# Kernel tuning notes

Hardware: AMD Instinct MI355X
Metric: run time of the kernel (lower is better)

## Reference

```python
"""Hybrid decoder block: parallel gated merge (Griffin-style) of a causal multi-scale pooling mixer (PoolFormer-style) and an HGRN2 gated linear recurrence with state expansion, followed by a dense SwiGLU FFN.

Inputs:  x (BATCH, SEQ, D_MODEL) float32 plus per-layer parameters (leading DEPTH axis).
Output:  (BATCH, SEQ, D_MODEL), final RMSNorm applied.
"""
import jax, jax.numpy as jnp
from jax import lax

D_MODEL = 4096
BATCH = 1
SEQ = 8192
DEPTH = 1

EPS = 1e-6
POOL_WIDTH = D_MODEL // 2
POOL_WINDOWS = (2, 4, 8, 16)
N_POOL_GROUPS = len(POOL_WINDOWS)
POOL_GROUP = POOL_WIDTH // N_POOL_GROUPS
HGRN_WIDTH = D_MODEL // 2
HGRN_HEAD_DIM = 128
HGRN_HEADS = HGRN_WIDTH // HGRN_HEAD_DIM
CHUNK = 64
D_FF = -(-8 * D_MODEL // (3 * 256)) * 256
N_IN = POOL_WIDTH + 4 * HGRN_WIDTH + 2 * D_MODEL
SPLITS = (POOL_WIDTH,
          POOL_WIDTH + HGRN_WIDTH,
          POOL_WIDTH + 2 * HGRN_WIDTH,
          POOL_WIDTH + 3 * HGRN_WIDTH,
          POOL_WIDTH + 4 * HGRN_WIDTH,
          POOL_WIDTH + 4 * HGRN_WIDTH + D_MODEL)


def rms_norm(x, w):
    xf = x.astype(jnp.float32)
    y = xf * lax.rsqrt(jnp.mean(xf * xf, axis=-1, keepdims=True) + EPS)
    return (y * w.astype(jnp.float32)).astype(x.dtype)


def causal_multiscale_pool(z):
    """z: (B,T,POOL_WIDTH) -> (B,T,N_POOL_GROUPS,POOL_GROUP) float32.
    Group g: mean over trailing window POOL_WINDOWS[g] (positions max(0,t-w+1)..t, pad excluded) minus z_t."""
    B, T, _ = z.shape
    zf = z.astype(jnp.float32).reshape(B, T, N_POOL_GROUPS, POOL_GROUP)
    cs = jnp.concatenate([jnp.zeros((B, 1, N_POOL_GROUPS, POOL_GROUP), jnp.float32),
                          jnp.cumsum(zf, axis=1)], axis=1)
    t = jnp.arange(T)
    outs = []
    for gi, w in enumerate(POOL_WINDOWS):
        start = jnp.maximum(t + 1 - w, 0)
        window_sum = cs[:, 1:, gi] - cs[:, start, gi]
        count = (t + 1 - start).astype(jnp.float32)[None, :, None]
        outs.append(window_sum / count)
    pooled = jnp.stack(outs, axis=2)
    return pooled - zf


def hgrn2_chunkwise(q, k, v, log_f):
    """q,k,log_f: (B,T,H,DK); v: (B,T,H,DV), float32.
    S_t = diag(f_t) S_{t-1} + k_t v_t^T,  o_t = S_t^T q_t, with k_t = 1 - f_t. Returns (B,T,H,DV)."""
    B, T, H, DK = q.shape
    DV = v.shape[-1]
    n = T // CHUNK

    def to_chunks(a):
        return a.reshape(B, n, CHUNK, H, a.shape[-1]).transpose(1, 0, 3, 2, 4)

    qc, kc, vc, gc = to_chunks(q), to_chunks(k), to_chunks(v), to_chunks(log_f)
    causal = jnp.tril(jnp.ones((CHUNK, CHUNK), dtype=bool))[:, :, None]

    def step(S, inp):
        qb, kb, vb, gb = inp
        b = jnp.cumsum(gb, axis=2)
        diff = b[:, :, :, None, :] - b[:, :, None, :, :]
        decay = jnp.exp(jnp.where(causal, diff, -jnp.inf))
        scores = jnp.einsum('bhtk,bhtsk,bhsk->bhts', qb, decay, kb)
        o_intra = jnp.einsum('bhts,bhsv->bhtv', scores, vb)
        o_inter = jnp.einsum('bhtk,bhkv->bhtv', qb * jnp.exp(b), S)
        b_end = b[:, :, -1:, :]
        k_dec = kb * jnp.exp(b_end - b)
        S_new = jnp.exp(b_end[:, :, 0, :])[..., None] * S + jnp.einsum('bhsk,bhsv->bhkv', k_dec, vb)
        return S_new, o_intra + o_inter

    S0 = jnp.zeros((B, H, DK, DV), jnp.float32)
    _, ys = lax.scan(step, S0, (qc, kc, vc, gc))
    return ys.transpose(1, 0, 3, 2, 4).reshape(B, T, H, DV)


def setup_inputs(seed: int = 0) -> dict:
    key = jax.random.key(seed)
    ks = jax.random.split(key, 16)
    f32 = jnp.float32

    def dense(k, shape, fan_in):
        return jax.random.normal(k, shape, f32) * (fan_in ** -0.5)

    def gain(k, shape):
        return 1.0 + 0.02 * jax.random.normal(k, shape, f32)

    L = DEPTH
    return {
        "x": jax.random.normal(ks[0], (BATCH, SEQ, D_MODEL), f32),
        "g_mix": gain(ks[1], (L, D_MODEL)),
        "w_in": dense(ks[2], (L, D_MODEL, N_IN), D_MODEL),
        "w_pool_group": dense(ks[3], (L, N_POOL_GROUPS, POOL_GROUP, POOL_GROUP), POOL_GROUP),
        "pool_scale": gain(ks[4], (L, POOL_WIDTH)),
        "lb_param": 0.5 * jax.random.normal(ks[5], (L + 1, HGRN_WIDTH), f32),
        "hgrn_norm": gain(ks[6], (L, HGRN_WIDTH)),
        "w_up_pool": dense(ks[7], (L, POOL_WIDTH, D_MODEL), POOL_WIDTH),
        "w_up_hgrn": dense(ks[8], (L, HGRN_WIDTH, D_MODEL), HGRN_WIDTH),
        "w_out": dense(ks[9], (L, D_MODEL, D_MODEL), D_MODEL),
        "g_ffn": gain(ks[10], (L, D_MODEL)),
        "w_ffn_gate": dense(ks[11], (L, D_MODEL, D_FF), D_MODEL),
        "w_ffn_up": dense(ks[12], (L, D_MODEL, D_FF), D_MODEL),
        "w_ffn_down": dense(ks[13], (L, D_FF, D_MODEL), D_FF),
        "g_final": gain(ks[14], (D_MODEL,)),
    }


def reference(x, g_mix, w_in, w_pool_group, pool_scale, lb_param, hgrn_norm,
              w_up_pool, w_up_hgrn, w_out, g_ffn, w_ffn_gate, w_ffn_up, w_ffn_down, g_final):
    B, T, _ = x.shape
    f32 = jnp.float32
    lower_bounds = jnp.cumsum(jax.nn.softmax(lb_param.astype(f32), axis=0), axis=0)

    def heads(a):
        return a.reshape(B, T, HGRN_HEADS, HGRN_HEAD_DIM)

    h = x
    for l in range(DEPTH):
        u = rms_norm(h, g_mix[l])
        proj = u @ w_in[l]
        z_pool, q, f_logit, i_in, o_gate, gate_a, gate_b = jnp.split(proj, SPLITS, axis=-1)

        pooled = causal_multiscale_pool(z_pool).astype(x.dtype)
        y_pool = jnp.einsum('btng,nge->btne', pooled, w_pool_group[l])
        y_pool = (y_pool * pool_scale[l].reshape(N_POOL_GROUPS, POOL_GROUP)).reshape(B, T, POOL_WIDTH)

        lb = lower_bounds[l]
        f = lb + (1.0 - lb) * jax.nn.sigmoid(f_logit.astype(f32))
        k = 1.0 - f
        log_f = jnp.log(f)
        qh = jax.nn.silu(q.astype(f32))
        o = hgrn2_chunkwise(heads(qh), heads(k), heads(i_in.astype(f32)), heads(log_f))
        o = rms_norm(o, hgrn_norm[l].reshape(HGRN_HEADS, HGRN_HEAD_DIM))
        y_hgrn = (o.reshape(B, T, HGRN_WIDTH) * jax.nn.silu(o_gate.astype(f32))).astype(x.dtype)

        merged = (jax.nn.sigmoid(gate_a) * (y_pool @ w_up_pool[l])
                  + jax.nn.sigmoid(gate_b) * (y_hgrn @ w_up_hgrn[l]))
        h = h + merged @ w_out[l]

        v = rms_norm(h, g_ffn[l])
        h = h + (jax.nn.silu(v @ w_ffn_gate[l]) * (v @ w_ffn_up[l])) @ w_ffn_down[l]

    return rms_norm(h, g_final)
```

## Files before the change

kernel.hip:

```cpp
#include <hip/hip_runtime.h>
#include <cstdio>
#include <cstdint>

#ifndef PROBE_DUP
#define PROBE_DUP -1
#endif
#ifndef MK_N_LAUNCHES
#define MK_N_LAUNCHES 1
#endif

namespace pg8 {
#define PG8_LAS __attribute__((address_space(3)))
typedef unsigned short bf16_t;
typedef short bf16x8 __attribute__((ext_vector_type(8)));
typedef float f32x4 __attribute__((ext_vector_type(4)));
typedef unsigned u32x4 __attribute__((ext_vector_type(4)));
typedef unsigned u32x2 __attribute__((ext_vector_type(2)));
constexpr int BM = 256, BK = 64, HALF = 128, HTB = HALF * BK * 2  , STAGE_BYTES = 8 * HTB, NXCD = 8, WGM = 8;

__host__ __device__ __forceinline__ int lds_byte(int r, int c) { const int st = (r >> 4) * 2 + (c >> 5), rr = r & 15, cc = c & 31, ob = rr * 64 + cc * 2; return st * 1024 + (ob ^ (((ob >> 9) & 1) << 5)); }
__host__ __device__ __forceinline__ void stage_rc(int b, int& R, int& C) { const int st = b / 1024, sb = b % 1024, swz = sb ^ (((sb >> 9) & 1) << 5); R = (st >> 1) * 16 + swz / 64; C = (st & 1) * 32 + (swz % 64) / 2; }
__host__ __device__ __forceinline__ int perm32(int rho) { const int n = rho >> 4, i = rho & 15; return 8 * (i >> 2) + 4 * n + (i & 3); }

struct Unit { int pm, pn; };
struct Gemm { const bf16_t* A; const bf16_t* Bt; int M, N, K, lda, ldb, agrp_shift, agrp_stride; };

struct StaticOrder {
    int nM, nN, nwg, G, c;
    __host__ __device__ void init(int M, int N, int G_, int c_) { nM = M / BM; nN = N / BM; nwg = nM * nN; G = G_; c = c_; }
    __host__ __device__ bool next(int i, Unit& u) const {
        const long L = (long)i * G + c; if (L >= nwg) return false;
        int wgid = (int)L; { const int q = nwg / NXCD, r = nwg % NXCD, xcd = wgid % NXCD, off = wgid / NXCD; wgid = (xcd < r ? xcd * (q + 1) : r * (q + 1) + (xcd - r) * q) + off; }
        const int nig = WGM * nN, gid = wgid / nig, fm = gid * WGM, gsz = (nM - fm) < WGM ? (nM - fm) : WGM;
        u.pm = fm + ((wgid % nig) % gsz); u.pn = (wgid % nig) / gsz; return true;
    }
    __device__ __forceinline__ void a_ready(const Unit&) const {}
    __device__ __forceinline__ void done(const Unit&) const {}
};

__device__ __forceinline__ unsigned cvt_pk_bf16(float lo, float hi) { unsigned r; asm volatile("v_cvt_pk_bf16_f32 %0, %1, %2" : "=v"(r) : "v"(lo), "v"(hi)); return r; }
__device__ __forceinline__ float bf_lo(unsigned w) { return __uint_as_float(w << 16); }
__device__ __forceinline__ float bf_hi(unsigned w) { return __uint_as_float(w & 0xffff0000u); }
__device__ __forceinline__ float fsigmoid(float x) { return __builtin_amdgcn_rcpf(1.0f + __expf(-x)); }
__device__ __forceinline__ float fsilu(float x) { return x * fsigmoid(x); }

template <class Epi, class Sched, bool ALIGN_EPI = false, bool SP2 = false>
__device__ __forceinline__ void gemm_phase(PG8_LAS unsigned char* lds, const Gemm g, const Sched& S, const Epi& E) {
    const int tid = threadIdx.x, wid = __builtin_amdgcn_readfirstlane(tid >> 6), lane = tid & 63, wr = wid >> 2, wc = wid & 3, fr = lane & 15, fq = lane >> 4;
    const int K = g.K, nt = K / BK;
    unsigned voffA[2], voffB[2];
#pragma unroll
    for (int i = 0; i < 2; ++i) { int R, C; stage_rc(tid * 16 + i * 8192, R, C); const int Rb = Epi::PERM ? ((R & ~31) + perm32(R & 31)) : R;
        voffA[i] = (unsigned)(R * g.lda + C) * 2u; voffB[i] = (unsigned)(Rb * g.ldb + C) * 2u; }
    const size_t kstep = (size_t)(BK * 2);
    const size_t hstepA = (size_t)HALF * g.lda * 2, hstepB = (size_t)HALF * g.ldb * 2;
    const size_t tstepA = 2 * hstepA, tstepB = 2 * hstepB;
    const unsigned ldsw = (unsigned)wid * 1024u;
    const int aoff = lds_byte(wr * 64 + fr, fq * 8), boff = lds_byte(wc * 32 + fr, fq * 8);
// ... 87 lines not shown
                    for (int n = 0; n < 2; ++n) acc[a][b][m][n] = (f32x4){0.f, 0.f, 0.f, 0.f};
        cur = nxt; cA = nA; cB = nB; ++ui;
        if constexpr (ALIGN_EPI) { if (wr == 1) PG8_BAR; }
    }
    PG8_WAIT_V(0);
    if constexpr (!ALIGN_EPI) { if (wr == 0) PG8_BAR; }
    PG8_BAR;
#undef PG8_ABASE
#undef PG8_SA
#undef PG8_SB
#undef PG8_STAGE
#undef PG8_LDA
#undef PG8_LDB
#undef PG8_MMA
#undef PG8_WAIT_V
#undef PG8_WAIT_L
#undef PG8_BAR
#undef PG8_SCHED
}
}

constexpr int NWAVES = 8;
constexpr int T = 8192, D = 4096, PW = 2048, HW = 2048, NH = 16, HD = 128, DFF = 11008;
constexpr int NIN = PW + 4 * HW + 2 * D;
constexpr float EPS = 1e-6f;
constexpr int NPHASE = 11;
constexpr int N_LAUNCHES = MK_N_LAUNCHES;

constexpr size_t MiB = 1u << 20;
constexpr size_t WS_CTL = 0, CTL_ZERO_BYTES = 1 * MiB;
constexpr size_t WS_WIN = 1 * MiB;
constexpr size_t WS_WPG = WS_WIN + 144 * MiB;
constexpr size_t WS_WUP = WS_WPG + 2 * MiB;
constexpr size_t WS_WUH = WS_WUP + 16 * MiB;
constexpr size_t WS_WO = WS_WUH + 16 * MiB;
constexpr size_t WS_WGU = WS_WO + 32 * MiB;
constexpr size_t WS_WD = WS_WGU + 172 * MiB;
constexpr size_t WS_U = WS_WD + 86 * MiB;
constexpr size_t WS_PROJ = WS_U + 64 * MiB;
constexpr size_t WS_Z = WS_PROJ, WS_QS = WS_Z + 32 * MiB, WS_G = WS_QS + 32 * MiB, WS_KK = WS_G + 32 * MiB, WS_V = WS_KK + 32 * MiB, WS_OG = WS_V + 32 * MiB;
constexpr size_t WS_GA = WS_OG + 32 * MiB, WS_GB = WS_GA + 64 * MiB;
constexpr size_t WS_ACT = WS_PROJ;
constexpr size_t WS_P = WS_PROJ + 320 * MiB;
constexpr size_t WS_YP = WS_P + 32 * MiB, WS_YH = WS_YP + 32 * MiB;
constexpr size_t WS_H1B = WS_YH + 32 * MiB;
constexpr size_t WS_O = WS_H1B + 64 * MiB;
constexpr size_t WS_HU = WS_O, WS_HS = WS_O + 16 * MiB, WS_HD = WS_O + 32 * MiB;
constexpr size_t WS_SSQ1 = WS_O + 64 * MiB, WS_SSQ2 = WS_SSQ1 + 2 * MiB, WS_RS1 = WS_SSQ2 + 2 * MiB;
constexpr size_t WS_END = WS_RS1 + 1 * MiB;
static_assert(WS_ACT + (size_t)T * DFF * 2 <= WS_P, "ACT overlay fits the projection region");

constexpr int RING_OFF = 0, RING_BYTES = 131072;
constexpr int LDSCTL_OFF = RING_BYTES, MISC_OFF = LDSCTL_OFF + 320;
constexpr int LDS_BYTES = 147456;
static_assert(MISC_OFF + 128 <= LDS_BYTES, "LDS map");

#define GAS __attribute__((address_space(1)))
#define LAS __attribute__((address_space(3)))
typedef unsigned short bf16;
typedef unsigned v4u __attribute__((ext_vector_type(4)));
typedef unsigned v2u __attribute__((ext_vector_type(2)));
typedef float f32x4 __attribute__((ext_vector_type(4)));
typedef GAS unsigned gu32;
#define RLX_AGENT __ATOMIC_RELAXED, __HIP_MEMORY_SCOPE_AGENT
#define LDS_WAIT() asm volatile("s_waitcnt lgkmcnt(0)" ::: "memory")
#define VM_WAIT() asm volatile("s_waitcnt vmcnt(0)" ::: "memory")
__device__ __forceinline__ unsigned f2bf(float f) { unsigned u = __builtin_bit_cast(unsigned, f); return (u + 0x7fffu + ((u >> 16) & 1u)) >> 16; }
__device__ __forceinline__ unsigned pk2(float lo, float hi) { return f2bf(lo) | (f2bf(hi) << 16); }
__device__ __forceinline__ float bf2f(unsigned short b) { return __uint_as_float(((unsigned)b) << 16); }

#define XB_TMO      128
#define XB_XCNT(j)  (256  + 64 * (j))
#define XB_XSUB(j)  (1280 + 64 * (j))
#define XB_XGEN(j)  (2304 + 64 * (j))
#define XB_TOP      3328
#define XB_TOPGEN   3392
#define XCD_BAR_WORDS 3456
#define XB_SPIN_CAP (1u << 18)
__device__ __forceinline__ unsigned xb_ld(unsigned* p)              { return __hip_atomic_load(p, __ATOMIC_RELAXED, __HIP_MEMORY_SCOPE_AGENT); }
__device__ __forceinline__ unsigned xb_add(unsigned* p, unsigned v) { return __hip_atomic_fetch_add(p, v, __ATOMIC_RELAXED, __HIP_MEMORY_SCOPE_AGENT); }
__device__ __forceinline__ unsigned xb_xcc_id() { return (unsigned)__builtin_amdgcn_s_getreg((3 << 11) | 20) & 0xFu; }
#define XB_SPIN(cond, bar) do { unsigned _sp = 0; while (cond) { __builtin_amdgcn_s_sleep(1); \
    if ((++_sp & 255u) == 0u) { if (xb_ld(&(bar)[XB_TMO])) break; if (_sp > XB_SPIN_CAP) { atomicAdd(&(bar)[XB_TMO], 1u); break; } } } } while (0)
struct XcdBarrier { unsigned* bar; unsigned x; volatile LAS unsigned* st; };
__device__ __forceinline__ XcdBarrier xcd_barrier_post(unsigned* bar, volatile LAS unsigned* st) {
    XcdBarrier b; b.bar = bar; b.x = xb_xcc_id(); b.st = st;
    if (threadIdx.x == 0) (void)xb_add(&bar[XB_XCNT(b.x)], 1u);
    return b;
}
__device__ __forceinline__ void xcd_barrier_complete(unsigned* bar, unsigned x, unsigned& nloc, unsigned& nx) {
    const unsigned G = gridDim.x * gridDim.y * gridDim.z;
    unsigned sum, cnt, mine, sp = 0u;
    for (;;) {
        sum = 0u; cnt = 0u; mine = 0u;
#pragma unroll
        for (unsigned j = 0; j < 16; ++j) { const unsigned c = xb_ld(&bar[XB_XCNT(j)]); sum += c; cnt += (c > 0u) ? 1u : 0u; mine = (j == x) ? c : mine; }
        if (sum == G) break;
        __builtin_amdgcn_s_sleep(1);
        if ((++sp & 255u) == 0u) { if (xb_ld(&bar[XB_TMO])) break; if (sp > XB_SPIN_CAP) { atomicAdd(&bar[XB_TMO], 1u); break; } }
    }
    nloc = mine > 0u ? mine : 1u; nx = cnt > 0u ? cnt : 1u;
}
__device__ __forceinline__ void xcd_barrier(const XcdBarrier& b) {
    asm volatile("s_waitcnt vmcnt(0)" ::: "memory");
    __syncthreads();
    if (threadIdx.x == 0) {
        unsigned* bar = b.bar;
        __builtin_amdgcn_s_waitcnt(0);
// ... 109 lines not shown
                    v1[0] *= bf_lo(gw.z); v1[1] *= bf_hi(gw.z); v1[2] *= bf_lo(gw.w); v1[3] *= bf_hi(gw.w);
                    *(f32x4*)(X + ro + bj * HALF) = v0; *(f32x4*)(X + ro + bj * HALF + 4) = v1; } }
    }
};
struct EpiGateAddBf16 {
    static constexpr bool PERM = true;
    const float* X; const bf16* GT; bf16* O;
    __device__ __forceinline__ void operator()(const f32x4 (&acc)[2][2][4][2], const Unit& u, int wr, int wc, int fr, int fq) const {
        const int row0 = u.pm * BM + wr * 64 + fr, col0 = u.pn * BM + wc * 32 + 8 * fq;
#pragma unroll
        for (int ai = 0; ai < 2; ++ai)
#pragma unroll
            for (int m = 0; m < 4; ++m) { const size_t ro = (size_t)(row0 + ai * HALF + m * 16) * D + col0;
#pragma unroll
                for (int bj = 0; bj < 2; ++bj) { const pg8::u32x4 gw = *(const pg8::u32x4*)(GT + ro + bj * HALF);
                    const f32x4 x0 = *(const f32x4*)(X + ro + bj * HALF), x1 = *(const f32x4*)(X + ro + bj * HALF + 4);
                    f32x4 v0 = acc[ai][bj][m][0], v1 = acc[ai][bj][m][1];
                    v0[0] = x0[0] + v0[0] * bf_lo(gw.x); v0[1] = x0[1] + v0[1] * bf_hi(gw.x); v0[2] = x0[2] + v0[2] * bf_lo(gw.y); v0[3] = x0[3] + v0[3] * bf_hi(gw.y);
                    v1[0] = x1[0] + v1[0] * bf_lo(gw.z); v1[1] = x1[1] + v1[1] * bf_hi(gw.z); v1[2] = x1[2] + v1[2] * bf_lo(gw.w); v1[3] = x1[3] + v1[3] * bf_hi(gw.w);
                    pg8::u32x4 w; w.x = cvt_pk_bf16(v0[0], v0[1]); w.y = cvt_pk_bf16(v0[2], v0[3]); w.z = cvt_pk_bf16(v1[0], v1[1]); w.w = cvt_pk_bf16(v1[2], v1[3]);
                    *(pg8::u32x4*)(O + ro + bj * HALF) = w; } }
    }
};
template <bool WITH_HB> struct EpiResid {
    static constexpr bool PERM = true;
    const float* R; float* H; bf16* HB; const float* gain; float* SSQ;
    __device__ __forceinline__ void operator()(const f32x4 (&acc)[2][2][4][2], const Unit& u, int wr, int wc, int fr, int fq) const {
        const int row0 = u.pm * BM + wr * 64 + fr, col0 = u.pn * BM + wc * 32 + 8 * fq;
        f32x4 gv[2][2];
        if (WITH_HB) {
#pragma unroll
            for (int bj = 0; bj < 2; ++bj)
#pragma unroll
                for (int n = 0; n < 2; ++n) gv[bj][n] = *(const f32x4*)(gain + col0 + bj * HALF + 4 * n);
        }
#pragma unroll
        for (int ai = 0; ai < 2; ++ai)
#pragma unroll
            for (int m = 0; m < 4; ++m) { const int row = row0 + ai * HALF + m * 16; const size_t ro = (size_t)row * D + col0; float ss = 0.f;
#pragma unroll
                for (int bj = 0; bj < 2; ++bj) {
                    const f32x4 h0 = *(const f32x4*)(R + ro + bj * HALF) + acc[ai][bj][m][0], h1 = *(const f32x4*)(R + ro + bj * HALF + 4) + acc[ai][bj][m][1];
                    ss += (h0[0] * h0[0] + h0[1] * h0[1]) + (h0[2] * h0[2] + h0[3] * h0[3]) + (h1[0] * h1[0] + h1[1] * h1[1]) + (h1[2] * h1[2] + h1[3] * h1[3]);
                    *(f32x4*)(H + ro + bj * HALF) = h0; *(f32x4*)(H + ro + bj * HALF + 4) = h1;
                    if (WITH_HB) { const f32x4 a0 = h0 * gv[bj][0], a1 = h1 * gv[bj][1];
                        pg8::u32x4 w; w.x = cvt_pk_bf16(a0[0], a0[1]); w.y = cvt_pk_bf16(a0[2], a0[3]); w.z = cvt_pk_bf16(a1[0], a1[1]); w.w = cvt_pk_bf16(a1[2], a1[3]);
                        *(pg8::u32x4*)(HB + ro + bj * HALF) = w; }
                }
                ss += __shfl_xor(ss, 16); ss += __shfl_xor(ss, 32);
                if (fq == 0) SSQ[(size_t)(u.pn * 4 + wc) * T + row] = ss;
            }
    }
};
struct EpiSwiGLU {
    static constexpr bool PERM = true;
    bf16* O; const float* RS;
    __device__ __forceinline__ void operator()(const f32x4 (&acc)[2][2][4][2], const Unit& u, int wr, int wc, int fr, int fq) const {
        const int row0 = u.pm * BM + wr * 64 + fr, col0 = u.pn * HALF + wc * 32 + 8 * fq;
#pragma unroll
        for (int ai = 0; ai < 2; ++ai)
#pragma unroll
            for (int m = 0; m < 4; ++m) { const int row = row0 + ai * HALF + m * 16; const float r = RS[row];
                float o[8];
#pragma unroll
                for (int n = 0; n < 2; ++n)
#pragma unroll
                    for (int j = 0; j < 4; ++j) { const float gt = acc[ai][0][m][n][j] * r, up = acc[ai][1][m][n][j] * r; o[4 * n + j] = fsilu(gt) * up; }
                pg8::u32x4 w; w.x = cvt_pk_bf16(o[0], o[1]); w.y = cvt_pk_bf16(o[2], o[3]); w.z = cvt_pk_bf16(o[4], o[5]); w.w = cvt_pk_bf16(o[6], o[7]);
                *(pg8::u32x4*)(O + (size_t)row * DFF + col0) = w; }
    }
};

struct Frame {
    LAS unsigned char* lds;
    volatile LAS unsigned* MISC;
    gu32* ctl;
    int tid, lane, wave;
    int vcu, G;
};
__device__ __forceinline__ float wave_sum(float v) {
#pragma unroll
    for (int o = 1; o < 64; o <<= 1) v += __shfl_xor(v, o);
    return v;
}
__device__ __forceinline__ void p0_transpose_item(const float* W, int N, bf16* WT, int ldt, int rowmode, LAS float* scr, int kb, int nb, int lane) {
    const int k0 = 64 * kb, n0 = 32 * nb;
    const int lk = lane >> 3, ln = (lane & 7) * 4;
#pragma unroll
    for (int i = 0; i < 8; ++i) { const int kk = 8 * i + lk; const f32x4 v = *(const GAS f32x4*)(W + (size_t)(k0 + kk) * N + n0 + ln);
        scr[kk * 33 + ln] = v[0]; scr[kk * 33 + ln + 1] = v[1]; scr[kk * 33 + ln + 2] = v[2]; scr[kk * 33 + ln + 3] = v[3]; }
    LDS_WAIT(); asm volatile("" ::: "memory");
    const int c = lane & 7;
#pragma unroll
    for (int j = 0; j < 4; ++j) { const int n = (lane >> 3) + 8 * j; const LAS float* s = scr + (8 * c) * 33 + n;
        v4u o; o.x = pk2(s[0 * 33], s[1 * 33]); o.y = pk2(s[2 * 33], s[3 * 33]); o.z = pk2(s[4 * 33], s[5 * 33]); o.w = pk2(s[6 * 33], s[7 * 33]);
        const int ng = n0 + n; const int row = rowmode == 0 ? ng : ((ng >> 7) * 256 + (rowmode == 2 ? 128 : 0) + (ng & 127));
        *(GAS v4u*)(WT + (size_t)row * ldt + k0 + 8 * c) = o; }
    LDS_WAIT(); asm volatile("" ::: "memory");
}
__device__ __forceinline__ void p0_transpose_matrix(const float* W, int K, int N, bf16* WT, int ldt, int rowmode, LAS float* scr, int gw, int NGW, int lane) {
    const int nblk = N / 32, nitems = (K / 64) * nblk;
    for (int it = gw; it < nitems; it += NGW) p0_transpose_item(W, N, WT, ldt, rowmode, scr, it / nblk, it % nblk, lane);
}

constexpr int HG_QA = 0, HG_KA = HG_QA + 8704, HG_KDT = HG_KA + 8704, HG_VT = HG_KDT + 10240, HG_ST = HG_VT + 10240, HG_P = HG_ST + 34816, HG_OCT = HG_P + 2560, HG_DEC = HG_OCT + 2048, HG_SSQ = HG_DEC + 512, HG_END = HG_SSQ + 1024;
static_assert(HG_END <= RING_BYTES, "HGRN LDS map");
typedef short bf16x8_t __attribute__((ext_vector_type(8)));
template <bool FULL>
__device__ __forceinline__ void hgrn_pass(LAS unsigned char* lds, int h, int sc, const bf16* QS, const bf16* Gl, const bf16* KK, const bf16* Vv, const bf16* OG, const float* hnorm,
                                          float* Ubuf, float* Dtot, const float* Sin, bf16* YH, int tid, int lane, int w) {
    const int k = tid & 127, ro = tid >> 7, fr = lane & 15, q = lane >> 4;
    LAS bf16* QA = (LAS bf16*)(lds + HG_QA); LAS bf16* KA = (LAS bf16*)(lds + HG_KA); LAS bf16* KDT = (LAS bf16*)(lds + HG_KDT); LAS bf16* VT = (LAS bf16*)(lds + HG_VT);
    LAS bf16* ST = (LAS bf16*)(lds + HG_ST); LAS bf16* Pm = (LAS bf16*)(lds + HG_P); LAS float* OCT = (LAS float*)(lds + HG_OCT); LAS float* DEC = (LAS float*)(lds + HG_DEC); LAS float* SSQ = (LAS float*)(lds + HG_SSQ);
    const size_t item = (size_t)(h * 16 + sc);
    f32x4 S[8];
#pragma unroll
    for (int kb = 0; kb < 8; ++kb) {
        if (FULL) {
#pragma unroll
            for (int r = 0; r < 4; ++r) S[kb][r] = Sin[(item << 14) + (size_t)(16 * kb + 4 * q + r) * 128 + 16 * w + fr];
        } else S[kb] = (f32x4){0.f, 0.f, 0.f, 0.f};
    }
    if (FULL) { for (int i = tid; i < 32 * 40; i += 512) Pm[i] = 0; }
    const size_t cb = (size_t)h * HD;
    const int t00 = sc * 512;
    const float hn = FULL ? hnorm[h * HD + 16 * w + fr] : 0.f;
    float btot = 0.f;
    unsigned short cg[8], ck[8], cv[8], cq[8];
#pragma unroll
    for (int j = 0; j < 8; ++j) { const size_t ro_ = (size_t)(t00 + 8 * ro + j) * HW + cb + k; cg[j] = Gl[ro_]; ck[j] = KK[ro_]; cv[j] = Vv[ro_]; cq[j] = FULL ? QS[ro_] : (unsigned short)0; }
#pragma unroll 1
    for (int blk = 0; blk < 16; ++blk) {
        const int t0 = t00 + 32 * blk;
        unsigned short ng[8], nk[8], nv[8], nq[8], og[8];
        if (blk < 15) {
#pragma unroll
            for (int j = 0; j < 8; ++j) { const size_t ro_ = (size_t)(t0 + 32 + 8 * ro + j) * HW + cb + k; ng[j] = Gl[ro_]; nk[j] = KK[ro_]; nv[j] = Vv[ro_]; nq[j] = FULL ? QS[ro_] : (unsigned short)0; }
        } else {
#pragma unroll
            for (int j = 0; j < 8; ++j) { ng[j] = 0; nk[j] = 0; nv[j] = 0; nq[j] = 0; }
        }
        if (FULL) {
#pragma unroll
            for (int tb = 0; tb < 2; ++tb)
#pragma unroll
                for (int r = 0; r < 4; ++r) og[tb * 4 + r] = OG[(size_t)(t0 + 16 * tb + 4 * q + r) * HW + cb + 16 * w + fr];
        }
        float c[8]; c[0] = bf2f(cg[0]);
#pragma unroll
        for (int j = 1; j < 8; ++j) c[j] = c[j - 1] + bf2f(cg[j]);
        OCT[ro * 128 + k] = c[7];
        __syncthreads();
        const float o0 = OCT[k], o1 = OCT[128 + k], o2 = OCT[256 + k], o3 = OCT[384 + k];
        const float off = (ro > 0 ? o0 : 0.f) + (ro > 1 ? o1 : 0.f) + (ro > 2 ? o2 : 0.f); const float b32 = (o0 + o1) + (o2 + o3);
        btot += b32;
        { unsigned kdw[4], vw[4];
#pragma unroll
          for (int j = 0; j < 8; j += 2) {
              const float b0 = off + c[j], b1 = off + c[j + 1]; const float k0 = bf2f(ck[j]), k1 = bf2f(ck[j + 1]);
              kdw[j >> 1] = pk2(k0 * __expf(b32 - b0), k1 * __expf(b32 - b1)); vw[j >> 1] = (unsigned)cv[j] | ((unsigned)cv[j + 1] << 16);
              if (FULL) { const float e0 = __expf(b0), e1 = __expf(b1); const float i0 = __expf(fminf(-b0, 80.f)), i1 = __expf(fminf(-b1, 80.f));
                  QA[(8 * ro + j) * 136 + k] = (bf16)f2bf(bf2f(cq[j]) * e0); QA[(8 * ro + j + 1) * 136 + k] = (bf16)f2bf(bf2f(cq[j + 1]) * e1);
                  KA[(8 * ro + j) * 136 + k] = (bf16)f2bf(k0 * i0); KA[(8 * ro + j + 1) * 136 + k] = (bf16)f2bf(k1 * i1); }
          }
          *(LAS v4u*)(KDT + k * 40 + 8 * ro) = (v4u){kdw[0], kdw[1], kdw[2], kdw[3]};
          *(LAS v4u*)(VT + k * 40 + 8 * ro) = (v4u){vw[0], vw[1], vw[2], vw[3]}; }
        if (ro == 0) DEC[k] = __expf(b32);
        if (FULL) {
#pragma unroll
            for (int kb = 0; kb < 8; ++kb) { v2u wv; wv.x = pk2(S[kb][0], S[kb][1]); wv.y = pk2(S[kb][2], S[kb][3]); *(LAS v2u*)(ST + (16 * w + fr) * 136 + 16 * kb + 4 * q) = wv; }
        }
        __syncthreads();
        f32x4 oacc[2] = {(f32x4){0.f, 0.f, 0.f, 0.f}, (f32x4){0.f, 0.f, 0.f, 0.f}};
        const bf16x8_t bV = *(const LAS bf16x8_t*)(VT + (16 * w + fr) * 40 + 8 * q);
        if (FULL) {
            if (w < 3) {
                const int tb = w > 0 ? 1 : 0, sb = w > 1 ? 1 : 0; f32x4 pa = (f32x4){0.f, 0.f, 0.f, 0.f};
#pragma unroll
                for (int kk = 0; kk < 4; ++kk) { const bf16x8_t a = *(const LAS bf16x8_t*)(QA + (16 * tb + fr) * 136 + 32 * kk + 8 * q); const bf16x8_t b = *(const LAS bf16x8_t*)(KA + (16 * sb + fr) * 136 + 32 * kk + 8 * q);
                    pa = __builtin_amdgcn_mfma_f32_16x16x32_bf16(a, b, pa, 0, 0, 0); }
#pragma unroll
                for (int r = 0; r < 4; ++r) { const int t = 16 * tb + 4 * q + r, s_ = 16 * sb + fr; Pm[t * 40 + s_] = (bf16)f2bf(s_ <= t ? pa[r] : 0.f); }
            }
#pragma unroll
            for (int tb = 0; tb < 2; ++tb)
#pragma unroll
                for (int kk = 0; kk < 4; ++kk) { const bf16x8_t a = *(const LAS bf16x8_t*)(QA + (16 * tb + fr) * 136 + 32 * kk + 8 * q); const bf16x8_t b = *(const LAS bf16x8_t*)(ST + (16 * w + fr) * 136 + 32 * kk + 8 * q);
                    oacc[tb] = __builtin_amdgcn_mfma_f32_16x16x32_bf16(a, b, oacc[tb], 0, 0, 0); }
        }
#pragma unroll
        for (int kb = 0; kb < 8; ++kb) { const f32x4 d4 = *(const LAS f32x4*)(DEC + 16 * kb + 4 * q); const bf16x8_t a = *(const LAS bf16x8_t*)(KDT + (16 * kb + fr) * 40 + 8 * q);
            S[kb] = __builtin_amdgcn_mfma_f32_16x16x32_bf16(a, bV, S[kb] * d4, 0, 0, 0); }
        if (FULL) {
            __syncthreads();
#pragma unroll
            for (int tb = 0; tb < 2; ++tb) { const bf16x8_t a = *(const LAS bf16x8_t*)(Pm + (16 * tb + fr) * 40 + 8 * q); oacc[tb] = __builtin_amdgcn_mfma_f32_16x16x32_bf16(a, bV, oacc[tb], 0, 0, 0); }
#pragma unroll
            for (int tb = 0; tb < 2; ++tb)
#pragma unroll
                for (int r = 0; r < 4; ++r) { float ss = oacc[tb][r] * oacc[tb][r]; ss += __shfl_xor(ss, 1); ss += __shfl_xor(ss, 2); ss += __shfl_xor(ss, 4); ss += __shfl_xor(ss, 8);
                    if (fr == 0) SSQ[(16 * tb + 4 * q + r) * 8 + w] = ss; }
            __syncthreads();
#pragma unroll
            for (int tb = 0; tb < 2; ++tb)
#pragma unroll
                for (int r = 0; r < 4; ++r) { const int t = 16 * tb + 4 * q + r; const f32x4 p0 = *(const LAS f32x4*)(SSQ + t * 8), p1 = *(const LAS f32x4*)(SSQ + t * 8 + 4);
                    const float tot = ((p0[0] + p0[1]) + (p0[2] + p0[3])) + ((p1[0] + p1[1]) + (p1[2] + p1[3])); const float rinv = 1.0f / sqrtf(tot * (1.0f / HD) + EPS);
                    YH[(size_t)(t0 + t) * HW + cb + 16 * w + fr] = (bf16)f2bf(oacc[tb][r] * rinv * hn * bf2f(og[tb * 4 + r])); }
        }
#pragma unroll
        for (int j = 0; j < 8; ++j) { cg[j] = ng[j]; ck[j] = nk[j]; cv[j] = nv[j]; cq[j] = nq[j]; }
    }
    if (!FULL) {
#pragma unroll
        for (int kb = 0; kb < 8; ++kb)
#pragma unroll
            for (int r = 0; r < 4; ++r) Ubuf[(item << 14) + (size_t)(16 * kb + 4 * q + r) * 128 + 16 * w + fr] = S[kb][r];
        if (ro == 0) Dtot[item * 128 + k] = __expf(btot);
    }
    __syncthreads();
}

struct Args { const float* in[15]; float* out; unsigned char* ws; int ph_lo, ph_hi, li, pad; };

__global__ void __launch_bounds__(NWAVES * 64, 2) fwd(Args args) {
    extern __shared__ __attribute__((aligned(16))) unsigned char lds[];
    Frame F;
    F.lds = (LAS unsigned char*)lds;
    F.MISC = (volatile LAS unsigned*)(F.lds + MISC_OFF);
    F.tid = threadIdx.x; F.lane = F.tid & 63; F.wave = __builtin_amdgcn_readfirstlane(F.tid >> 6);
    F.G = gridDim.x; { const int bx = blockIdx.x; F.vcu = (F.G % 8 == 0) ? (bx % 8) * (F.G / 8) + bx / 8 : bx; }
    unsigned char* ws = args.ws;
    F.ctl = (gu32*)(ws + WS_CTL);
    const float* x = args.in[0]; const float* g_mix = args.in[1]; const float* w_in = args.in[2]; const float* w_pg = args.in[3]; const float* pool_scale = args.in[4];
    const float* lb_param = args.in[5]; const float* hgrn_norm = args.in[6]; const float* w_up_pool = args.in[7]; const float* w_up_hgrn = args.in[8]; const float* w_out = args.in[9];
    const float* g_ffn = args.in[10]; const float* w_gate = args.in[11]; const float* w_up = args.in[12]; const float* w_down = args.in[13]; const float* g_final = args.in[14];
    float* out = args.out;
    bf16* WinT = (bf16*)(ws + WS_WIN); bf16* WpgT = (bf16*)(ws + WS_WPG); bf16* WupT = (bf16*)(ws + WS_WUP); bf16* WuhT = (bf16*)(ws + WS_WUH); bf16* WoT = (bf16*)(ws + WS_WO);
    bf16* WguT = (bf16*)(ws + WS_WGU); bf16* WdT = (bf16*)(ws + WS_WD);
    bf16* U = (bf16*)(ws + WS_U); bf16* MG = U;
    bf16* Zb = (bf16*)(ws + WS_Z); bf16* QSb = (bf16*)(ws + WS_QS); bf16* Gb = (bf16*)(ws + WS_G); bf16* KKb = (bf16*)(ws + WS_KK); bf16* Vb = (bf16*)(ws + WS_V); bf16* OGb = (bf16*)(ws + WS_OG);
    bf16* GAb = (bf16*)(ws + WS_GA); bf16* GBb = (bf16*)(ws + WS_GB); bf16* ACT = (bf16*)(ws + WS_ACT);
    bf16* Pb = (bf16*)(ws + WS_P); bf16* YP = (bf16*)(ws + WS_YP); bf16* YH = (bf16*)(ws + WS_YH); bf16* H1B = (bf16*)(ws + WS_H1B);
    float* HU = (float*)(ws + WS_HU); float* HS = (float*)(ws + WS_HS); float* HDt = (float*)(ws + WS_HD); float* SSQ1 = (float*)(ws + WS_SSQ1); float* SSQ2 = (float*)(ws + WS_SSQ2); float* RS1 = (float*)(ws + WS_RS1);

    for (int u = F.tid; u < (LDS_BYTES - LDSCTL_OFF) / 4; u += NWAVES * 64) ((LAS unsigned*)(F.lds + LDSCTL_OFF))[u] = 0u;
    __syncthreads();
    XcdBarrier bar; bar.bar = (unsigned*)(F.ctl + 4096); bar.x = 0; bar.st = nullptr;
    if (N_LAUNCHES == 1) bar = xcd_barrier_post((unsigned*)(F.ctl + 4096), F.MISC + 8);
#define GRID_BAR() do { if (N_LAUNCHES == 1) xcd_barrier(bar); } while (0)
    const int lo = args.ph_lo, hi = args.ph_hi;
#define IN(k) (lo <= (k) && (k) < hi)
#define BOTH(k) (IN(k) && IN((k) + 1))
    const int gw = F.vcu * NWAVES + F.wave, NGW = F.G * NWAVES;
    const int gt = F.vcu * (NWAVES * 64) + F.tid, NGT = F.G * NWAVES * 64;

    if (IN(0)) {
        LAS float* scr = (LAS float*)(F.lds + RING_OFF + F.wave * 16384);
        p0_transpose_matrix(w_in, D, NIN, WinT, D, 0, scr, gw, NGW, F.lane);
#pragma unroll 1
        for (int gi = 0; gi < 4; ++gi) p0_transpose_matrix(w_pg + (size_t)gi * 512 * 512, 512, 512, WpgT + (size_t)gi * 512 * 512, 512, 0, scr, gw, NGW, F.lane);
        p0_transpose_matrix(w_up_pool, PW, D, WupT, PW, 0, scr, gw, NGW, F.lane);
        p0_transpose_matrix(w_up_hgrn, HW, D, WuhT, HW, 0, scr, gw, NGW, F.lane);
        p0_transpose_matrix(w_out, D, D, WoT, D, 0, scr, gw, NGW, F.lane);
        p0_transpose_matrix(w_gate, D, DFF, WguT, D, 1, scr, gw, NGW, F.lane);
        p0_transpose_matrix(w_up, D, DFF, WguT, D, 2, scr, gw, NGW, F.lane);
        p0_transpose_matrix(w_down, DFF, D, WdT, DFF, 0, scr, gw, NGW, F.lane);
        for (int m = gw; m < T; m += NGW) {
            const GAS f32x4* xr = (const GAS f32x4*)(x + (size_t)m * D) + F.lane; const GAS f32x4* gr = (const GAS f32x4*)g_mix + F.lane;
            f32x4 v[16]; float s = 0.f;
#pragma unroll
            for (int j = 0; j < 16; ++j) { v[j] = xr[64 * j]; s += (v[j][0] * v[j][0] + v[j][1] * v[j][1]) + (v[j][2] * v[j][2] + v[j][3] * v[j][3]); }
            const float r = 1.0f / sqrtf(wave_sum(s) * (1.0f / D) + EPS);
            GAS v2u* o8 = (GAS v2u*)(U + (size_t)m * D) + F.lane;
#pragma unroll
            for (int j = 0; j < 16; ++j) { const f32x4 gg = gr[64 * j]; v2u w; w.x = pk2(v[j][0] * r * gg[0], v[j][1] * r * gg[1]); w.y = pk2(v[j][2] * r * gg[2], v[j][3] * r * gg[3]); o8[64 * j] = w; }
        }
        if (BOTH(0)) GRID_BAR();
    }
    if (IN(1)) {
        pg8::Gemm g{U, WinT, T, NIN, D, D, D, 0, 0}; pg8::StaticOrder S; S.init(T, NIN, F.G, (int)blockIdx.x);
        EpiProj E{Zb, lb_param};
        pg8::gemm_phase<EpiProj, pg8::StaticOrder, true, true>(F.lds + RING_OFF, g, S, E);
        if (BOTH(1)) GRID_BAR();
    }
    if (IN(2)) {
        for (int it = gt; it < T * (PW / 8); it += NGT) {
            const int t = it >> 8, c8 = (it & 255) * 8; const int w = 2 << (c8 >> 9); const int cnt = (t + 1 < w) ? t + 1 : w;
            float s[8], z0[8];
#pragma unroll
            for (int j = 0; j < 8; ++j) s[j] = 0.f;
            for (int d = 0; d < cnt; ++d) { const v4u q = *(const GAS v4u*)(Zb + (size_t)(t - d) * PW + c8);
                const float e[8] = {bf_lo(q.x), bf_hi(q.x), bf_lo(q.y), bf_hi(q.y), bf_lo(q.z), bf_hi(q.z), bf_lo(q.w), bf_hi(q.w)};
#pragma unroll
                for (int j = 0; j < 8; ++j) { s[j] += e[j]; if (d == 0) z0[j] = e[j]; } }
            const float inv = 1.0f / (float)cnt; v4u o;
            o.x = pk2(s[0] * inv - z0[0], s[1] * inv - z0[1]); o.y = pk2(s[2] * inv - z0[2], s[3] * inv - z0[3]); o.z = pk2(s[4] * inv - z0[4], s[5] * inv - z0[5]); o.w = pk2(s[6] * inv - z0[6], s[7] * inv - z0[7]);
            *(GAS v4u*)(Pb + (size_t)t * PW + c8) = o;
        }
        for (int b = F.vcu; b < NH * 16; b += F.G)
            hgrn_pass<false>(F.lds + RING_OFF, b >> 4, b & 15, QSb, Gb, KKb, Vb, OGb, hgrn_norm, HU, HDt, HS, YH, F.tid, F.lane, F.wave);
        if (BOTH(2)) GRID_BAR();
    }
    if (IN(3)) {
        pg8::Gemm g{Pb, WpgT, T, PW, 512, PW, 512, 1, 512}; pg8::StaticOrder S; S.init(T, PW, F.G, (int)blockIdx.x);
        EpiScaleBf16 E{YP, PW, pool_scale};
        pg8::gemm_phase<EpiScaleBf16, pg8::StaticOrder, true, true>(F.lds + RING_OFF, g, S, E);
        for (int e = gt; e < NH * HD * HD; e += NGT) {
            const int h = e >> 14, kv = e & 16383, k = kv >> 7; float Sc = 0.f;
#pragma unroll
            for (int sc = 0; sc < 16; ++sc) { const size_t it = (size_t)(h * 16 + sc); HS[(it << 14) + kv] = Sc; Sc = HDt[it * 128 + k] * Sc + HU[(it << 14) + kv]; }
        }
        if (BOTH(3)) GRID_BAR();
    }
    if (IN(4)) {
        for (int b = F.vcu; b < NH * 16; b += F.G)
            hgrn_pass<true>(F.lds + RING_OFF, b >> 4, b & 15, QSb, Gb, KKb, Vb, OGb, hgrn_norm, HU, HDt, HS, YH, F.tid, F.lane, F.wave);
        { pg8::Gemm g{YP, WupT, T, D, PW, PW, PW, 0, 0}; pg8::StaticOrder S; S.init(T, D, F.G, (int)blockIdx.x);
          EpiGateF32 E{out, GAb};
          pg8::gemm_phase<EpiGateF32, pg8::StaticOrder, true, true>(F.lds + RING_OFF, g, S, E); }
        if (BOTH(4)) GRID_BAR();
    }
    if (IN(5)) {
        { pg8::Gemm g{YH, WuhT, T, D, HW, HW, HW, 0, 0}; pg8::StaticOrder S; S.init(T, D, F.G, (int)blockIdx.x);
          EpiGateAddBf16 E{out, GBb, MG};
          pg8::gemm_phase<EpiGateAddBf16, pg8::StaticOrder, true, true>(F.lds + RING_OFF, g, S, E); }
        if (BOTH(5)) GRID_BAR();
    }
    if (IN(6)) {
        pg8::Gemm g{MG, WoT, T, D, D, D, D, 0, 0}; pg8::StaticOrder S; S.init(T, D, F.G, (int)blockIdx.x);
        EpiResid<true> E{x, out, H1B, g_ffn, SSQ1};
        pg8::gemm_phase<EpiResid<true>, pg8::StaticOrder, true, true>(F.lds + RING_OFF, g, S, E);
        if (BOTH(6)) GRID_BAR();
    }
    if (IN(7)) {
        for (int r = gt; r < T; r += NGT) { float s = 0.f;
#pragma unroll 8
            for (int p = 0; p < 64; ++p) s += SSQ1[(size_t)p * T + r];
            RS1[r] = 1.0f / sqrtf(s * (1.0f / D) + EPS); }
        if (BOTH(7)) GRID_BAR();
    }
    if (IN(8)) {
        pg8::Gemm g{H1B, WguT, T, 2 * DFF, D, D, D, 0, 0}; pg8::StaticOrder S; S.init(T, 2 * DFF, F.G, (int)blockIdx.x);
        EpiSwiGLU E{ACT, RS1};
        pg8::gemm_phase<EpiSwiGLU, pg8::StaticOrder, true, true>(F.lds + RING_OFF, g, S, E);
        if (BOTH(8)) GRID_BAR();
    }
    if (IN(9)) {
        pg8::Gemm g{ACT, WdT, T, D, DFF, DFF, DFF, 0, 0}; pg8::StaticOrder S; S.init(T, D, F.G, (int)blockIdx.x);
        EpiResid<false> E{out, out, nullptr, nullptr, SSQ2};
        pg8::gemm_phase<EpiResid<false>, pg8::StaticOrder, true, true>(F.lds + RING_OFF, g, S, E);
        if (BOTH(9)) GRID_BAR();
    }
    if (IN(10)) {
        for (int m = gw; m < T; m += NGW) {
            const float r = 1.0f / sqrtf(wave_sum(SSQ2[(size_t)F.lane * T + m]) * (1.0f / D) + EPS);
            GAS f32x4* orow = (GAS f32x4*)(out + (size_t)m * D) + F.lane; const GAS f32x4* gr = (const GAS f32x4*)g_final + F.lane;
#pragma unroll
            for (int j = 0; j < 16; ++j) { const f32x4 v = orow[64 * j]; const f32x4 gg = gr[64 * j]; orow[64 * j] = v * r * gg; }
        }
    }
#undef IN
#undef BOTH
#undef GRID_BAR
}

extern "C" void kernel_launch(void* const* d_in, const int* in_sizes, int n_in, void* d_out, int out_size, void* d_ws, size_t ws_size, hipStream_t stream) {
    static int grid = 0;
    if (grid == 0) {
        if (n_in != 15 || in_sizes[0] != T * D || out_size != T * D || ws_size < WS_END) { fprintf(stderr, "kernel_launch: unexpected shapes: n_in %d in0 %d out %d ws %zu (need %zu)\n", n_in, n_in > 0 ? in_sizes[0] : -1, out_size, ws_size, (size_t)WS_END); grid = -1; return; }
        int dev = 0, cus = 0, per_cu = 0;
        if (hipGetDevice(&dev) != hipSuccess || hipDeviceGetAttribute(&cus, hipDeviceAttributeMultiprocessorCount, dev) != hipSuccess) { grid = -1; return; }
        if (hipFuncSetAttribute((const void*)fwd, hipFuncAttributeMaxDynamicSharedMemorySize, LDS_BYTES) != hipSuccess) { fprintf(stderr, "kernel_launch: hipFuncSetAttribute failed\n"); grid = -1; return; }
        if (hipOccupancyMaxActiveBlocksPerMultiprocessor(&per_cu, (const void*)fwd, NWAVES * 64, LDS_BYTES) != hipSuccess || per_cu < 1) fprintf(stderr, "kernel_launch: occupancy query says %d\n", per_cu);
        (void)hipGetLastError();
        grid = cus;
    }
    if (grid < 0) return;
    if (hipMemsetAsync((char*)d_ws + WS_CTL, 0, CTL_ZERO_BYTES, stream) != hipSuccess) return;
    Args a{};
    for (int i = 0; i < 15; ++i) a.in[i] = (const float*)d_in[i];
    a.out = (float*)d_out; a.ws = (unsigned char*)d_ws;
    for (int li = 0; li < N_LAUNCHES; ++li) {
        a.ph_lo = (N_LAUNCHES == NPHASE) ? li : 0; a.ph_hi = (N_LAUNCHES == NPHASE) ? li + 1 : NPHASE; a.li = li;
        hipLaunchKernelGGL(fwd, dim3(grid), dim3(NWAVES * 64), LDS_BYTES, stream, a);
        if (N_LAUNCHES == NPHASE && li == PROBE_DUP) hipLaunchKernelGGL(fwd, dim3(grid), dim3(NWAVES * 64), LDS_BYTES, stream, a);
        const hipError_t le = hipPeekAtLastError();
        if (le != hipSuccess) { fprintf(stderr, "kernel_launch: launch %d failed: %s\n", li, hipGetErrorName(le)); break; }
    }
}
```

Baseline: 3.821 ms.

## Sliding-window pooling, deeper HGRN prefetch, fold RMS scale into SwiGLU phase

```diff
diff --git a/kernel.hip b/kernel.hip
--- a/kernel.hip
+++ b/kernel.hip
@@ -4,6 +4,9 @@
 
 #ifndef PROBE_DUP
 #define PROBE_DUP -1
+#endif
+#ifndef PROBE_REPS
+#define PROBE_REPS 1
 #endif
 #ifndef MK_N_LAUNCHES
 #define MK_N_LAUNCHES 1
@@ -197,8 +200,9 @@
 
 constexpr int RING_OFF = 0, RING_BYTES = 131072;
 constexpr int LDSCTL_OFF = RING_BYTES, MISC_OFF = LDSCTL_OFF + 320;
+constexpr int RS_OFF = LDSCTL_OFF + 1024, RS_PANELS = 8;
 constexpr int LDS_BYTES = 147456;
-static_assert(MISC_OFF + 128 <= LDS_BYTES, "LDS map");
+static_assert(MISC_OFF + 128 <= RS_OFF && RS_OFF + RS_PANELS * 1024 <= LDS_BYTES, "LDS map");
 
 #define GAS __attribute__((address_space(1)))
 #define LAS __attribute__((address_space(3)))
@@ -414,15 +418,28 @@
             }
     }
 };
+struct EpiNull {
+    static constexpr bool PERM = true;
+    __device__ __forceinline__ void operator()(const f32x4 (&acc)[2][2][4][2], const Unit&, int, int, int, int) const {
+#pragma unroll
+        for (int ai = 0; ai < 2; ++ai)
+#pragma unroll
+            for (int bj = 0; bj < 2; ++bj)
+#pragma unroll
+                for (int m = 0; m < 4; ++m)
+#pragma unroll
+                    for (int n = 0; n < 2; ++n) asm volatile("" :: "v"(acc[ai][bj][m][n]));
+    }
+};
 struct EpiSwiGLU {
     static constexpr bool PERM = true;
-    bf16* O; const float* RS;
+    bf16* O; const LAS float* RS; int pm_lo;
     __device__ __forceinline__ void operator()(const f32x4 (&acc)[2][2][4][2], const Unit& u, int wr, int wc, int fr, int fq) const {
         const int row0 = u.pm * BM + wr * 64 + fr, col0 = u.pn * HALF + wc * 32 + 8 * fq;
 #pragma unroll
         for (int ai = 0; ai < 2; ++ai)
 #pragma unroll
-            for (int m = 0; m < 4; ++m) { const int row = row0 + ai * HALF + m * 16; const float r = RS[row];
+            for (int m = 0; m < 4; ++m) { const int row = row0 + ai * HALF + m * 16; const float r = RS[row - pm_lo * BM];
                 float o[8];
 #pragma unroll
                 for (int n = 0; n < 2; ++n)
@@ -463,6 +480,30 @@
 __device__ __forceinline__ void p0_transpose_matrix(const float* W, int K, int N, bf16* WT, int ldt, int rowmode, LAS float* scr, int gw, int NGW, int lane) {
     const int nblk = N / 32, nitems = (K / 64) * nblk;
     for (int it = gw; it < nitems; it += NGW) p0_transpose_item(W, N, WT, ldt, rowmode, scr, it / nblk, it % nblk, lane);
+}
+
+template <int W>
+__device__ __forceinline__ void pool_item(const bf16* Z, bf16* P, int t4, int c8) {
+    v4u rows[W + 3];
+#pragma unroll
+    for (int i = 0; i < W + 3; ++i) { const int t = t4 - (W - 1) + i; rows[i] = (t >= 0) ? *(const GAS v4u*)(Z + (size_t)t * PW + c8) : (v4u){0u, 0u, 0u, 0u}; }
+    float s[8];
+#pragma unroll
+    for (int j = 0; j < 8; ++j) s[j] = 0.f;
+#pragma unroll
+    for (int i = 0; i < W - 1; ++i) { const v4u q = rows[i];
+        s[0] += pg8::bf_lo(q.x); s[1] += pg8::bf_hi(q.x); s[2] += pg8::bf_lo(q.y); s[3] += pg8::bf_hi(q.y); s[4] += pg8::bf_lo(q.z); s[5] += pg8::bf_hi(q.z); s[6] += pg8::bf_lo(q.w); s[7] += pg8::bf_hi(q.w); }
+#pragma unroll
+    for (int r = 0; r < 4; ++r) {
+        const v4u q = rows[W - 1 + r]; const float z[8] = {pg8::bf_lo(q.x), pg8::bf_hi(q.x), pg8::bf_lo(q.y), pg8::bf_hi(q.y), pg8::bf_lo(q.z), pg8::bf_hi(q.z), pg8::bf_lo(q.w), pg8::bf_hi(q.w)};
+#pragma unroll
+        for (int j = 0; j < 8; ++j) s[j] += z[j];
+        const int t = t4 + r; const float inv = 1.0f / (float)(t + 1 < W ? t + 1 : W);
+        v4u o; o.x = pk2(s[0] * inv - z[0], s[1] * inv - z[1]); o.y = pk2(s[2] * inv - z[2], s[3] * inv - z[3]); o.z = pk2(s[4] * inv - z[4], s[5] * inv - z[5]); o.w = pk2(s[6] * inv - z[6], s[7] * inv - z[7]);
+        *(GAS v4u*)(P + (size_t)t * PW + c8) = o;
+        const v4u d = rows[r];
+        s[0] -= pg8::bf_lo(d.x); s[1] -= pg8::bf_hi(d.x); s[2] -= pg8::bf_lo(d.y); s[3] -= pg8::bf_hi(d.y); s[4] -= pg8::bf_lo(d.z); s[5] -= pg8::bf_hi(d.z); s[6] -= pg8::bf_lo(d.w); s[7] -= pg8::bf_hi(d.w);
+    }
 }
 
 constexpr int HG_QA = 0, HG_KA = HG_QA + 8704, HG_KDT = HG_KA + 8704, HG_VT = HG_KDT + 10240, HG_ST = HG_VT + 10240, HG_P = HG_ST + 34816, HG_OCT = HG_P + 2560, HG_DEC = HG_OCT + 2048, HG_SSQ = HG_DEC + 512, HG_END = HG_SSQ + 1024;
@@ -488,25 +529,29 @@
     const int t00 = sc * 512;
     const float hn = FULL ? hnorm[h * HD + 16 * w + fr] : 0.f;
     float btot = 0.f;
-    unsigned short cg[8], ck[8], cv[8], cq[8];
+    unsigned short cg[8], ck[8], cv[8], cq[8], ng[8], nk[8], nv[8], nq[8], og[8];
 #pragma unroll
     for (int j = 0; j < 8; ++j) { const size_t ro_ = (size_t)(t00 + 8 * ro + j) * HW + cb + k; cg[j] = Gl[ro_]; ck[j] = KK[ro_]; cv[j] = Vv[ro_]; cq[j] = FULL ? QS[ro_] : (unsigned short)0; }
+#pragma unroll
+    for (int j = 0; j < 8; ++j) { const size_t ro_ = (size_t)(t00 + 32 + 8 * ro + j) * HW + cb + k; ng[j] = Gl[ro_]; nk[j] = KK[ro_]; nv[j] = Vv[ro_]; nq[j] = FULL ? QS[ro_] : (unsigned short)0; }
+    if (FULL) {
+#pragma unroll
+        for (int tb = 0; tb < 2; ++tb)
+#pragma unroll
+            for (int r = 0; r < 4; ++r) og[tb * 4 + r] = OG[(size_t)(t00 + 16 * tb + 4 * q + r) * HW + cb + 16 * w + fr];
+    }
 #pragma unroll 1
     for (int blk = 0; blk < 16; ++blk) {
         const int t0 = t00 + 32 * blk;
-        unsigned short ng[8], nk[8], nv[8], nq[8], og[8];
-        if (blk < 15) {
-#pragma unroll
-            for (int j = 0; j < 8; ++j) { const size_t ro_ = (size_t)(t0 + 32 + 8 * ro + j) * HW + cb + k; ng[j] = Gl[ro_]; nk[j] = KK[ro_]; nv[j] = Vv[ro_]; nq[j] = FULL ? QS[ro_] : (unsigned short)0; }
-        } else {
-#pragma unroll
-            for (int j = 0; j < 8; ++j) { ng[j] = 0; nk[j] = 0; nv[j] = 0; nq[j] = 0; }
-        }
-        if (FULL) {
+        unsigned short mg[8], mk[8], mv[8], mq[8], nog[8];
+        { const int tp = (blk < 14 ? t0 + 64 : t0);
+#pragma unroll
+          for (int j = 0; j < 8; ++j) { const size_t ro_ = (size_t)(tp + 8 * ro + j) * HW + cb + k; mg[j] = Gl[ro_]; mk[j] = KK[ro_]; mv[j] = Vv[ro_]; mq[j] = FULL ? QS[ro_] : (unsigned short)0; } }
+        if (FULL) { const int tp = (blk < 15 ? t0 + 32 : t0);
 #pragma unroll
             for (int tb = 0; tb < 2; ++tb)
 #pragma unroll
-                for (int r = 0; r < 4; ++r) og[tb * 4 + r] = OG[(size_t)(t0 + 16 * tb + 4 * q + r) * HW + cb + 16 * w + fr];
+                for (int r = 0; r < 4; ++r) nog[tb * 4 + r] = OG[(size_t)(tp + 16 * tb + 4 * q + r) * HW + cb + 16 * w + fr];
         }
         float c[8]; c[0] = bf2f(cg[0]);
 #pragma unroll
@@ -571,7 +616,7 @@
                     YH[(size_t)(t0 + t) * HW + cb + 16 * w + fr] = (bf16)f2bf(oacc[tb][r] * rinv * hn * bf2f(og[tb * 4 + r])); }
         }
 #pragma unroll
-        for (int j = 0; j < 8; ++j) { cg[j] = ng[j]; ck[j] = nk[j]; cv[j] = nv[j]; cq[j] = nq[j]; }
+        for (int j = 0; j < 8; ++j) { cg[j] = ng[j]; ck[j] = nk[j]; cv[j] = nv[j]; cq[j] = nq[j]; ng[j] = mg[j]; nk[j] = mk[j]; nv[j] = mv[j]; nq[j] = mq[j]; if (FULL) og[j] = nog[j]; }
     }
     if (!FULL) {
 #pragma unroll
@@ -647,18 +692,9 @@
         if (BOTH(1)) GRID_BAR();
     }
     if (IN(2)) {
-        for (int it = gt; it < T * (PW / 8); it += NGT) {
-            const int t = it >> 8, c8 = (it & 255) * 8; const int w = 2 << (c8 >> 9); const int cnt = (t + 1 < w) ? t + 1 : w;
-            float s[8], z0[8];
-#pragma unroll
-            for (int j = 0; j < 8; ++j) s[j] = 0.f;
-            for (int d = 0; d < cnt; ++d) { const v4u q = *(const GAS v4u*)(Zb + (size_t)(t - d) * PW + c8);
-                const float e[8] = {bf_lo(q.x), bf_hi(q.x), bf_lo(q.y), bf_hi(q.y), bf_lo(q.z), bf_hi(q.z), bf_lo(q.w), bf_hi(q.w)};
-#pragma unroll
-                for (int j = 0; j < 8; ++j) { s[j] += e[j]; if (d == 0) z0[j] = e[j]; } }
-            const float inv = 1.0f / (float)cnt; v4u o;
-            o.x = pk2(s[0] * inv - z0[0], s[1] * inv - z0[1]); o.y = pk2(s[2] * inv - z0[2], s[3] * inv - z0[3]); o.z = pk2(s[4] * inv - z0[4], s[5] * inv - z0[5]); o.w = pk2(s[6] * inv - z0[6], s[7] * inv - z0[7]);
-            *(GAS v4u*)(Pb + (size_t)t * PW + c8) = o;
+        for (int it = gw; it < (T / 4) * 4; it += NGW) {
+            const int t4 = (it >> 2) * 4, gi = it & 3, c8 = gi * 512 + F.lane * 8;
+            if (gi == 0) pool_item<2>(Zb, Pb, t4, c8); else if (gi == 1) pool_item<4>(Zb, Pb, t4, c8); else if (gi == 2) pool_item<8>(Zb, Pb, t4, c8); else pool_item<16>(Zb, Pb, t4, c8);
         }
         for (int b = F.vcu; b < NH * 16; b += F.G)
             hgrn_pass<false>(F.lds + RING_OFF, b >> 4, b & 15, QSb, Gb, KKb, Vb, OGb, hgrn_norm, HU, HDt, HS, YH, F.tid, F.lane, F.wave);
@@ -696,16 +732,20 @@
         if (BOTH(6)) GRID_BAR();
     }
     if (IN(7)) {
-        for (int r = gt; r < T; r += NGT) { float s = 0.f;
-#pragma unroll 8
-            for (int p = 0; p < 64; ++p) s += SSQ1[(size_t)p * T + r];
-            RS1[r] = 1.0f / sqrtf(s * (1.0f / D) + EPS); }
-        if (BOTH(7)) GRID_BAR();
     }
     if (IN(8)) {
         pg8::Gemm g{H1B, WguT, T, 2 * DFF, D, D, D, 0, 0}; pg8::StaticOrder S; S.init(T, 2 * DFF, F.G, (int)blockIdx.x);
-        EpiSwiGLU E{ACT, RS1};
-        pg8::gemm_phase<EpiSwiGLU, pg8::StaticOrder, true, true>(F.lds + RING_OFF, g, S, E);
+        LAS float* rsl = (LAS float*)(F.lds + RS_OFF);
+        { pg8::Unit u0; int pm_lo = 1 << 30, pm_hi = -1;
+          for (int i = 0; S.next(i, u0); ++i) { pm_lo = u0.pm < pm_lo ? u0.pm : pm_lo; pm_hi = u0.pm > pm_hi ? u0.pm : pm_hi; }
+          for (int pmx = pm_lo; pmx <= pm_hi && pmx < pm_lo + RS_PANELS; ++pmx)
+              for (int r = F.tid; r < 256; r += NWAVES * 64) { float sq = 0.f;
+#pragma unroll 8
+                  for (int p = 0; p < 64; ++p) sq += SSQ1[(size_t)p * T + pmx * 256 + r];
+                  rsl[(pmx - pm_lo) * 256 + r] = 1.0f / sqrtf(sq * (1.0f / D) + EPS); }
+          __syncthreads();
+          EpiSwiGLU E{ACT, rsl, pm_lo};
+          pg8::gemm_phase<EpiSwiGLU, pg8::StaticOrder, true, true>(F.lds + RING_OFF, g, S, E); }
         if (BOTH(8)) GRID_BAR();
     }
     if (IN(9)) {
@@ -722,6 +762,18 @@
             for (int j = 0; j < 16; ++j) { const f32x4 v = orow[64 * j]; const f32x4 gg = gr[64 * j]; orow[64 * j] = v * r * gg; }
         }
     }
+#if PROBE_DUP >= 11
+    if (IN(11)) {
+        pg8::Gemm g{U, WinT, T, NIN, D, D, D, 0, 0}; pg8::StaticOrder S; S.init(T, NIN, F.G, (int)blockIdx.x);
+        EpiNull E{};
+        pg8::gemm_phase<EpiNull, pg8::StaticOrder, true, true>(F.lds + RING_OFF, g, S, E);
+    }
+    if (IN(12)) {
+        pg8::Gemm g{ACT, WdT, T, D, DFF, DFF, DFF, 0, 0}; pg8::StaticOrder S; S.init(T, D, F.G, (int)blockIdx.x);
+        EpiNull E{};
+        pg8::gemm_phase<EpiNull, pg8::StaticOrder, true, true>(F.lds + RING_OFF, g, S, E);
+    }
+#endif
 #undef IN
 #undef BOTH
 #undef GRID_BAR
@@ -746,8 +798,11 @@
     for (int li = 0; li < N_LAUNCHES; ++li) {
         a.ph_lo = (N_LAUNCHES == NPHASE) ? li : 0; a.ph_hi = (N_LAUNCHES == NPHASE) ? li + 1 : NPHASE; a.li = li;
         hipLaunchKernelGGL(fwd, dim3(grid), dim3(NWAVES * 64), LDS_BYTES, stream, a);
-        if (N_LAUNCHES == NPHASE && li == PROBE_DUP) hipLaunchKernelGGL(fwd, dim3(grid), dim3(NWAVES * 64), LDS_BYTES, stream, a);
         const hipError_t le = hipPeekAtLastError();
         if (le != hipSuccess) { fprintf(stderr, "kernel_launch: launch %d failed: %s\n", li, hipGetErrorName(le)); break; }
     }
-}
+    if (N_LAUNCHES == NPHASE && PROBE_DUP >= 0) {
+        a.ph_lo = PROBE_DUP; a.ph_hi = PROBE_DUP + 1; a.li = 0;
+        for (int rep = 0; rep < PROBE_REPS; ++rep) hipLaunchKernelGGL(fwd, dim3(grid), dim3(NWAVES * 64), LDS_BYTES, stream, a);
+    }
+}
```

Result: no change. 3.805 ms (-0.4%).
